# Performance work log

Hardware: AMD Instinct MI355X
Metric: run time of the kernel (lower is better)

The kernel has to match this reference:

```python
import math
import jax
import jax.numpy as jnp
from jax import lax
import numpy as np

D_MODEL = 2048
BATCH = 1
SEQ = 8192
DEPTH = 4

HEAD_DIM = 128
MIX_HEADS = D_MODEL // HEAD_DIM
FOX_HEADS = MIX_HEADS // 4
SWA_HEADS = MIX_HEADS // 2
SWA_KV_HEADS = SWA_HEADS // 4
GLA_HEADS = MIX_HEADS - FOX_HEADS - SWA_HEADS
GLA_DK = HEAD_DIM // 2
GLA_DV = HEAD_DIM
GLA_GATE_RANK = 16
GLA_TAU = 16.0
GLA_CHUNK = 64
MIX_WIDTH = MIX_HEADS * HEAD_DIM
Q_BLOCK = 128
SWA_WINDOW = 128
NUM_BUCKETS = 32
T5_MAX_DISTANCE = 128
XATTN_HEADS = 4
MEM_LEN = 256
D_FF = ((8 * D_MODEL // 3 + 255) // 256) * 256
CONV_WIDTH = 3
EPS = 1e-6

IN_SPLITS = (FOX_HEADS * HEAD_DIM, FOX_HEADS * HEAD_DIM, FOX_HEADS * HEAD_DIM, FOX_HEADS,
             SWA_HEADS * HEAD_DIM, SWA_KV_HEADS * HEAD_DIM, SWA_KV_HEADS * HEAD_DIM,
             GLA_HEADS * GLA_DK, GLA_HEADS * GLA_DK, GLA_HEADS * GLA_DV, GLA_HEADS * GLA_DV,
             GLA_GATE_RANK)
IN_COLS = sum(IN_SPLITS)
IN_SPLIT_POINTS = tuple(int(v) for v in np.cumsum(IN_SPLITS)[:-1])


def rms_norm(x, g):
    xf = x.astype(jnp.float32)
    y = xf * lax.rsqrt(jnp.mean(xf * xf, axis=-1, keepdims=True) + EPS)
    return (y * g.astype(jnp.float32)).astype(x.dtype)


def fox_attention(q, k, v, f_logit):
    B, H, T, Dh = q.shape
    nb = T // Q_BLOCK
    c = jnp.cumsum(jax.nn.log_sigmoid(f_logit.astype(jnp.float32)), axis=-1)
    qb = q.reshape(B, H, nb, Q_BLOCK, Dh).transpose(2, 0, 1, 3, 4)
    cb = c.reshape(B, H, nb, Q_BLOCK).transpose(2, 0, 1, 3)
    kpos = jnp.arange(T)
    scale = Dh ** -0.5

    def block(args):
        qi, ci, i = args
        s = jnp.einsum('bhqd,bhkd->bhqk', qi, k).astype(jnp.float32) * scale
        s = s + ci[..., None] - c[:, :, None, :]
        qpos = i * Q_BLOCK + jnp.arange(Q_BLOCK)
        s = jnp.where(kpos[None, :] <= qpos[:, None], s, -jnp.inf)
        p = jax.nn.softmax(s, axis=-1).astype(v.dtype)
        return jnp.einsum('bhqk,bhkd->bhqd', p, v)

    o = lax.map(block, (qb, cb, jnp.arange(nb)))
    return o.transpose(1, 2, 0, 3, 4).reshape(B, H, T, Dh)


def t5_bucket(rel):
    n = jnp.maximum(rel, 0)
    max_exact = NUM_BUCKETS // 2
    nf = jnp.maximum(n, 1).astype(jnp.float32)
    large = max_exact + (jnp.log(nf / max_exact) / math.log(T5_MAX_DISTANCE / max_exact)
                         * (NUM_BUCKETS - max_exact)).astype(jnp.int32)
    large = jnp.minimum(large, NUM_BUCKETS - 1)
    return jnp.where(n < max_exact, n, large)


def swa_attention(q, k, v, sinks, t5_bias):
    B, Hq, T, Dh = q.shape
    Hkv = k.shape[1]
    G = Hq // Hkv
    W = SWA_WINDOW
    nb = T // W
    qb = q.reshape(B, Hkv, G, nb, W, Dh)

    def band(a):
        ab = a.reshape(B, Hkv, nb, W, Dh)
        prev = jnp.pad(ab[:, :, :-1], ((0, 0), (0, 0), (1, 0), (0, 0), (0, 0)))
        return jnp.concatenate([prev, ab], axis=3)

    kb, vb = band(k), band(v)
    s = jnp.einsum('bhgnqd,bhnkd->bhgnqk', qb, kb).astype(jnp.float32) * (Dh ** -0.5)
    i = jnp.arange(W)
    j = jnp.arange(2 * W)
    rel = (W + i)[:, None] - j[None, :]
    bias = t5_bias[t5_bucket(rel)].astype(jnp.float32)
    bias = jnp.transpose(bias, (2, 0, 1)).reshape(Hkv, G, 1, W, 2 * W)
    s = s + bias
    in_window = (rel >= 0) & (rel < W)
    blk = jnp.arange(nb)
    valid = in_window[None] & ((blk[:, None, None] > 0) | (j[None, None, :] >= W))
    s = jnp.where(valid, s, -jnp.inf)
    sink = jnp.broadcast_to(sinks.astype(jnp.float32).reshape(1, Hkv, G, 1, 1, 1), s.shape[:-1] + (1,))
    p = jax.nn.softmax(jnp.concatenate([s, sink], axis=-1), axis=-1)[..., :-1].astype(v.dtype)
    o = jnp.einsum('bhgnqk,bhnkd->bhgnqd', p, vb)
    return o.reshape(B, Hq, T, Dh)


def gla_chunked(q, k, v, log_a):
    B, H, T, dk = q.shape
    dv = v.shape[-1]
    C = GLA_CHUNK
    nc = T // C
    f32 = jnp.float32
    qc = (q.astype(f32) * (dk ** -0.5)).reshape(B, H, nc, C, dk)
    kc = k.astype(f32).reshape(B, H, nc, C, dk)
    vc = v.astype(f32).reshape(B, H, nc, C, dv)
    gc = log_a.astype(f32).reshape(B, H, nc, C, dk)
    b = jnp.cumsum(gc, axis=3)
    b_last = b[:, :, :, -1:, :]
    q_t = qc * jnp.exp(b)
    k_t = kc * jnp.exp(-b)
    k_end = kc * jnp.exp(b_last - b)
    causal = jnp.tril(jnp.ones((C, C), dtype=bool))
    A = jnp.where(causal, jnp.einsum('bhnqd,bhnkd->bhnqk', q_t, k_t), 0.0)
    o_intra = jnp.einsum('bhnqk,bhnkd->bhnqd', A, vc)
    kv = jnp.einsum('bhnkd,bhnke->bhnde', k_end, vc)
    decay = jnp.exp(b_last[:, :, :, 0, :])

    def step(S, inp):
        dec, kv_n = inp
        return dec[..., None] * S + kv_n, S

    S0 = jnp.zeros((B, H, dk, dv), f32)
    _, S_prev = lax.scan(step, S0, (jnp.moveaxis(decay, 2, 0), jnp.moveaxis(kv, 2, 0)))
    S_prev = jnp.moveaxis(S_prev, 0, 2)
    o_inter = jnp.einsum('bhnqd,bhnde->bhnqe', q_t, S_prev)
    return (o_intra + o_inter).reshape(B, H, T, dv).astype(v.dtype)


def hybrid_mixer(xn, w_in, b_f, sinks, t5_bias, w_gate, b_gate, gla_g, w_out):
    B, T, _ = xn.shape
    proj = xn @ w_in
    (fq, fk, fv, ff, sq, sk, sv, gq, gk, gv, gr, glr) = jnp.split(proj, IN_SPLIT_POINTS, axis=-1)

    def heads(a, n):
        return a.reshape(B, T, n, -1).transpose(0, 2, 1, 3)

    def merge(a):
        return a.transpose(0, 2, 1, 3).reshape(B, T, -1)

    o_fox = fox_attention(heads(fq, FOX_HEADS), heads(fk, FOX_HEADS), heads(fv, FOX_HEADS),
                          (ff + b_f).transpose(0, 2, 1))
    o_swa = swa_attention(heads(sq, SWA_HEADS), heads(sk, SWA_KV_HEADS), heads(sv, SWA_KV_HEADS),
                          sinks, t5_bias)
    log_a = jax.nn.log_sigmoid((glr @ w_gate + b_gate).astype(jnp.float32)) / GLA_TAU
    o_gla = gla_chunked(heads(gq, GLA_HEADS), heads(gk, GLA_HEADS), heads(gv, GLA_HEADS),
                        heads(log_a, GLA_HEADS))
    o_gla = merge(rms_norm(o_gla, gla_g)) * jax.nn.silu(gr)
    o = jnp.concatenate([merge(o_fox), merge(o_swa), o_gla], axis=-1)
    return o @ w_out


def cross_attention(xn, memn, wq, wkv, wo):
    B, T, _ = xn.shape
    M = memn.shape[1]
    q = (xn @ wq).reshape(B, T, XATTN_HEADS, HEAD_DIM)
    k, v = jnp.split((memn @ wkv).reshape(B, M, 2 * XATTN_HEADS, HEAD_DIM), 2, axis=2)
    s = jnp.einsum('bthd,bmhd->bhtm', q, k).astype(jnp.float32) * (HEAD_DIM ** -0.5)
    p = jax.nn.softmax(s, axis=-1).astype(v.dtype)
    o = jnp.einsum('bhtm,bmhd->bthd', p, v).reshape(B, T, XATTN_HEADS * HEAD_DIM)
    return o @ wo


def conv_ffn(xn, w_up, conv_w, conv_b, w_down):
    T = xn.shape[1]
    u = xn @ w_up
    up = jnp.pad(u, ((0, 0), (CONV_WIDTH - 1, 0), (0, 0)))
    uc = conv_b + conv_w[CONV_WIDTH - 1] * u
    for j in range(CONV_WIDTH - 1):
        uc = uc + conv_w[j] * up[:, j:j + T]
    gate, val = jnp.split(uc, 2, axis=-1)
    return (jax.nn.silu(gate) * val) @ w_down


def setup_inputs(seed: int = 0) -> dict:
    key = jax.random.key(seed)
    ks = jax.random.split(key, 24)
    nrm = jax.random.normal
    f32 = jnp.float32
    XW = XATTN_HEADS * HEAD_DIM
    return {
        'x': nrm(ks[0], (BATCH, SEQ, D_MODEL), f32),
        'mem': nrm(ks[1], (BATCH, MEM_LEN, D_MODEL), f32),
        'w_in': nrm(ks[2], (DEPTH, D_MODEL, IN_COLS), f32) * D_MODEL ** -0.5,
        'b_fox_f': 3.0 + 0.5 * nrm(ks[3], (DEPTH, FOX_HEADS), f32),
        'swa_sinks': 0.5 * nrm(ks[4], (DEPTH, SWA_HEADS), f32),
        't5_bias': 0.5 * nrm(ks[5], (NUM_BUCKETS, SWA_HEADS), f32),
        'w_gla_gate': nrm(ks[6], (DEPTH, GLA_GATE_RANK, GLA_HEADS * GLA_DK), f32) * GLA_GATE_RANK ** -0.5,
        'b_gla_gate': 0.1 * nrm(ks[7], (DEPTH, GLA_HEADS * GLA_DK), f32),
        'gla_norm': 1.0 + 0.02 * nrm(ks[8], (DEPTH, GLA_DV), f32),
        'w_mix_out': nrm(ks[9], (DEPTH, MIX_WIDTH, D_MODEL), f32) * MIX_WIDTH ** -0.5,
        'norm_mix': 1.0 + 0.02 * nrm(ks[10], (DEPTH, D_MODEL), f32),
        'norm_xattn': 1.0 + 0.02 * nrm(ks[11], (DEPTH, D_MODEL), f32),
        'norm_mem': 1.0 + 0.02 * nrm(ks[12], (DEPTH, D_MODEL), f32),
        'wq_x': nrm(ks[13], (DEPTH, D_MODEL, XW), f32) * D_MODEL ** -0.5,
        'wkv_x': nrm(ks[14], (DEPTH, D_MODEL, 2 * XW), f32) * D_MODEL ** -0.5,
        'wo_x': nrm(ks[15], (DEPTH, XW, D_MODEL), f32) * XW ** -0.5,
        'norm_ffn': 1.0 + 0.02 * nrm(ks[16], (DEPTH, D_MODEL), f32),
        'w_up': nrm(ks[17], (DEPTH, D_MODEL, 2 * D_FF), f32) * D_MODEL ** -0.5,
        'conv_w': nrm(ks[18], (DEPTH, CONV_WIDTH, 2 * D_FF), f32) * CONV_WIDTH ** -0.5,
        'conv_b': 0.02 * nrm(ks[19], (DEPTH, 2 * D_FF), f32),
        'w_down': nrm(ks[20], (DEPTH, D_FF, D_MODEL), f32) * D_FF ** -0.5,
        'final_norm': 1.0 + 0.02 * nrm(ks[21], (D_MODEL,), f32),
    }


def reference(x, mem, w_in, b_fox_f, swa_sinks, t5_bias, w_gla_gate, b_gla_gate, gla_norm,
              w_mix_out, norm_mix, norm_xattn, norm_mem, wq_x, wkv_x, wo_x, norm_ffn,
              w_up, conv_w, conv_b, w_down, final_norm):
    h = x
    for l in range(DEPTH):
        h = h + hybrid_mixer(rms_norm(h, norm_mix[l]), w_in[l], b_fox_f[l], swa_sinks[l], t5_bias,
                             w_gla_gate[l], b_gla_gate[l], gla_norm[l], w_mix_out[l])
        h = h + cross_attention(rms_norm(h, norm_xattn[l]), rms_norm(mem, norm_mem[l]),
                                wq_x[l], wkv_x[l], wo_x[l])
        h = h + conv_ffn(rms_norm(h, norm_ffn[l]), w_up[l], conv_w[l], conv_b[l], w_down[l])
    return rms_norm(h, final_norm)
```

## Files before the change

### kernel.hip

```cpp
#include <hip/hip_runtime.h>
#include <hip/hip_cooperative_groups.h>
#include <cstdio>
#include <cstdint>
namespace cg = cooperative_groups;

#define LAS __attribute__((address_space(3)))
typedef unsigned short bf16_t;
typedef short bf16x8 __attribute__((ext_vector_type(8)));
typedef float f32x4 __attribute__((ext_vector_type(4)));
typedef float f32x16 __attribute__((ext_vector_type(16)));
typedef unsigned u32x4 __attribute__((ext_vector_type(4)));
typedef unsigned u32x2 __attribute__((ext_vector_type(2)));

constexpr int T_ = 8192, D_ = 2048, L_ = 4, FF_ = 5632, INC = 4628, MEM_ = 256;
constexpr int NP = 3584;
constexpr int PJ_FQ = 0, PJ_FK = 512, PJ_SQ = 1024, PJ_SK = 2048, PJ_GQ = 2304, PJ_GK = 2560, PJ_GR = 2816, PJ_GT = 3328;
constexpr int VT_F = 0, VT_S = 512, VT_G = 768, NVT = 1280;
constexpr int NWIN = NP + NVT;
constexpr float EPS = 1e-6f, LOG2E = 1.4426950408889634f;
constexpr float NEG = -1e30f;

constexpr size_t MiB = 1ull << 20;
constexpr size_t SZ_WIN = (size_t)NWIN * D_ * 2, SZ_WOUT = (size_t)D_ * D_ * 2, SZ_WQ = 512ull * D_ * 2, SZ_WKV = 1024ull * D_ * 2,
                 SZ_WO = (size_t)D_ * 512 * 2, SZ_WUP = 2ull * FF_ * D_ * 2, SZ_WDN = (size_t)D_ * FF_ * 2;
// ... 19 lines not shown
constexpr size_t WS_C = WS_DEC + 1 * MiB;
constexpr size_t WS_END = WS_C + 1 * MiB;

constexpr int LDS_BYTES = 147456;

struct Params {
    const float *x, *mem, *w_in, *b_fox_f, *swa_sinks, *t5_bias, *w_gla_gate, *b_gla_gate, *gla_norm, *w_mix_out, *norm_mix, *norm_xattn, *norm_mem,
        *wq_x, *wkv_x, *wo_x, *norm_ffn, *w_up, *conv_w, *conv_b, *w_down, *final_norm;
    float* out; unsigned char* ws;
};

__device__ __forceinline__ unsigned cvt_pk_bf16(float lo, float hi) { unsigned r; asm("v_cvt_pk_bf16_f32 %0, %1, %2" : "=v"(r) : "v"(lo), "v"(hi)); return r; }
__device__ __forceinline__ float bf2f(unsigned short b) { return __uint_as_float((unsigned)b << 16); }
__device__ __forceinline__ float bflo(unsigned w) { return __uint_as_float(w << 16); }
__device__ __forceinline__ float bfhi(unsigned w) { return __uint_as_float(w & 0xffff0000u); }
__device__ __forceinline__ float logsig(float x) { return fminf(x, 0.f) - __logf(1.f + __expf(-fabsf(x))); }
__device__ __forceinline__ float ex2(float x) { return __builtin_amdgcn_exp2f(x); }
__device__ __forceinline__ bf16x8 pack8(float a0, float a1, float a2, float a3, float a4, float a5, float a6, float a7) {
    u32x4 w; w.x = cvt_pk_bf16(a0, a1); w.y = cvt_pk_bf16(a2, a3); w.z = cvt_pk_bf16(a4, a5); w.w = cvt_pk_bf16(a6, a7);
    return __builtin_bit_cast(bf16x8, w);
}
__device__ __forceinline__ float shx(float v, int off, int lane) { return __int_as_float(__builtin_amdgcn_ds_bpermute((lane ^ off) << 2, __float_as_int(v))); }
__device__ __forceinline__ float xmax(float v) { const auto r = __builtin_amdgcn_permlane32_swap(__float_as_uint(v), __float_as_uint(v), false, false); return fmaxf(__uint_as_float(r[0]), __uint_as_float(r[1])); }
__device__ __forceinline__ float xsum(float v) { const auto r = __builtin_amdgcn_permlane32_swap(__float_as_uint(v), __float_as_uint(v), false, false); return __uint_as_float(r[0]) + __uint_as_float(r[1]); }
#define MFMA32(a, b, c) __builtin_amdgcn_mfma_f32_32x32x16_bf16((a), (b), (c), 0, 0, 0)

struct AB { const char* A; const char* B; };
namespace pg8 {
constexpr int BM = 256, BK = 64, HALF = 128, HTB = HALF * BK * 2, STAGE_BYTES = 8 * HTB;
__host__ __device__ __forceinline__ int lds_byte(int r, int c) { const int st = (r >> 4) * 2 + (c >> 5), rr = r & 15, cc = c & 31, ob = rr * 64 + cc * 2; return st * 1024 + (ob ^ (((ob >> 9) & 1) << 5)); }
__host__ __device__ __forceinline__ void stage_rc(int b, int& R, int& C) { const int st = b / 1024, sb = b % 1024, swz = sb ^ (((sb >> 9) & 1) << 5); R = (st >> 1) * 16 + swz / 64; C = (st & 1) * 32 + (swz % 64) / 2; }
__host__ __device__ __forceinline__ int perm32(int rho) { const int n = rho >> 4, i = rho & 15; return 8 * (i >> 2) + 4 * n + (i & 3); }

template <class Epi, class Sched, bool APERM = false>
__device__ __forceinline__ void gemm_phase(LAS unsigned char* lds, const int tid_in, const int K, const Sched& S, const Epi& E) {
    typedef typename Sched::Unit Unit;
    int tid = tid_in; asm volatile("" : "+v"(tid));
    const int wid = __builtin_amdgcn_readfirstlane(tid >> 6), lane = tid & 63, wr = wid >> 2, wc = wid & 3, fr = lane & 15, fq = lane >> 4;
    const int nt = K / BK;
    unsigned voffA[2], voffB[2];
#pragma unroll
    for (int i = 0; i < 2; ++i) { int R, C; stage_rc(tid * 16 + i * 8192, R, C); const int Rb = Epi::PERM ? ((R & ~31) + perm32(R & 31)) : R;
        const int Ra = APERM ? (128 * (R >> 6) + 8 * (R & 15) + ((R >> 4) & 3)) : R;
        voffA[i] = (unsigned)(Ra * K + C) * 2u; voffB[i] = (unsigned)(Rb * K + C) * 2u; }
    const size_t kstep = (size_t)(BK * 2);
    const size_t hstep = (size_t)HALF * K * 2;
    const size_t hstepA = APERM ? (size_t)4 * K * 2 : hstep;
    const unsigned ldsw = (unsigned)wid * 1024u;
    const int aoff = lds_byte(wr * 64 + fr, fq * 8), boff = lds_byte(wc * 32 + fr, fq * 8);
#define PG8_SA(b, h) (((b) * 2 + (h)) * HTB)
#define PG8_SB(b, h) ((4 + (b) * 2 + (h)) * HTB)
#define PG8_STAGE(bufoff, gbase, voff) do { _Pragma("unroll") for (int _i = 0; _i < 2; ++_i) \
        __builtin_amdgcn_global_load_lds((const unsigned*)((const char*)(gbase) + (voff)[_i]), (LAS unsigned*)(lds + (bufoff) + ldsw + _i * 8192), 16, 0, 0); } while (0)
#define PG8_LDA(dst, b, h) do { _Pragma("unroll") for (int m = 0; m < 4; ++m) _Pragma("unroll") for (int k = 0; k < 2; ++k) dst[m][k] = *(const LAS bf16x8*)(lds + PG8_SA(b, h) + aoff + m * 2048 + k * 1024); } while (0)
#define PG8_LDB(dst, b, h) do { _Pragma("unroll") for (int n = 0; n < 2; ++n) _Pragma("unroll") for (int k = 0; k < 2; ++k) dst[n][k] = *(const LAS bf16x8*)(lds + PG8_SB(b, h) + boff + n * 2048 + k * 1024); } while (0)
#define PG8_MMA(ai, bj, At, Bt) do { __builtin_amdgcn_s_setprio(1); _Pragma("unroll") for (int m = 0; m < 4; ++m) _Pragma("unroll") for (int n = 0; n < 2; ++n) _Pragma("unroll") for (int k = 0; k < 2; ++k) \
        acc[ai][bj][m][n] = __builtin_amdgcn_mfma_f32_16x16x32_bf16(Bt[n][k], At[m][k], acc[ai][bj][m][n], 0, 0, 0); __builtin_amdgcn_s_setprio(0); } while (0)
#define PG8_WAIT_V(n) asm volatile("s_waitcnt vmcnt(" #n ")" ::: "memory")
#define PG8_WAIT_L(n) asm volatile("s_waitcnt lgkmcnt(" #n ")" ::: "memory")
#define PG8_BAR __builtin_amdgcn_s_barrier()
#define PG8_SCHED __builtin_amdgcn_sched_barrier(0)
    AB cur, nxt; int ui = 0;
    if (!S.next(0, cur)) return;
    f32x4 acc[2][2][4][2];
#pragma unroll
    for (int a = 0; a < 2; ++a)
#pragma unroll
        for (int b = 0; b < 2; ++b)
#pragma unroll
            for (int m = 0; m < 4; ++m)
#pragma unroll
                for (int n = 0; n < 2; ++n) acc[a][b][m][n] = (f32x4){0.f, 0.f, 0.f, 0.f};
    bf16x8 At[4][2], B0[2][2], B1[2][2];
    const char* cA = cur.A; const char* cB = cur.B;
    PG8_STAGE(PG8_SB(0, 0), cB, voffB); PG8_STAGE(PG8_SB(0, 1), cB + hstep, voffB); PG8_STAGE(PG8_SA(0, 0), cA, voffA); PG8_STAGE(PG8_SA(0, 1), cA + hstepA, voffA);
    if (wr == 1) PG8_BAR;
    PG8_WAIT_V(2); PG8_BAR;
    PG8_STAGE(PG8_SB(1, 0), cB + kstep, voffB); PG8_STAGE(PG8_SA(1, 0), cA + kstep, voffA); PG8_STAGE(PG8_SB(1, 1), cB + hstep + kstep, voffB);
    PG8_WAIT_V(6); PG8_BAR;
    for (;;) {
        const bool has_next = S.next(ui + 1, nxt);
        const char* nA = has_next ? nxt.A : cA; const char* nB = has_next ? nxt.B : cB;
        for (int t = 0; t < nt; t += 2) {
            const bool last = (t == nt - 2);
            const char* a1 = cA + (size_t)(t + 1) * kstep;
            const char* a2 = last ? nA : cA + (size_t)(t + 2) * kstep; const char* b2 = last ? nB : cB + (size_t)(t + 2) * kstep;
            const char* a3 = a2 + kstep; const char* b3 = b2 + kstep;
            PG8_LDB(B0, 0, 0); PG8_LDB(B1, 0, 1); PG8_SCHED; PG8_LDA(At, 0, 0); PG8_STAGE(PG8_SA(1, 1), a1 + hstepA, voffA);
            PG8_WAIT_V(8); PG8_WAIT_L(0); PG8_BAR; PG8_MMA(0, 0, At, B0); PG8_MMA(0, 1, At, B1); PG8_BAR; PG8_SCHED;
            PG8_LDA(At, 0, 1); PG8_STAGE(PG8_SB(0, 0), b2, voffB); PG8_STAGE(PG8_SB(0, 1), b2 + hstep, voffB); PG8_STAGE(PG8_SA(0, 0), a2, voffA);
            PG8_WAIT_V(8); PG8_WAIT_L(0); PG8_BAR; PG8_MMA(1, 0, At, B0); PG8_MMA(1, 1, At, B1); PG8_BAR; PG8_SCHED;
            PG8_LDB(B0, 1, 0); PG8_LDB(B1, 1, 1); PG8_SCHED; PG8_LDA(At, 1, 0); PG8_STAGE(PG8_SA(0, 1), a2 + hstepA, voffA);
            PG8_WAIT_V(8); PG8_WAIT_L(0); PG8_BAR; PG8_MMA(0, 0, At, B0); PG8_MMA(0, 1, At, B1); PG8_BAR; PG8_SCHED;
            PG8_LDA(At, 1, 1); PG8_STAGE(PG8_SB(1, 0), b3, voffB); PG8_STAGE(PG8_SB(1, 1), b3 + hstep, voffB); PG8_STAGE(PG8_SA(1, 0), a3, voffA);
            PG8_WAIT_V(8); PG8_WAIT_L(0); PG8_BAR; PG8_MMA(1, 0, At, B0); PG8_MMA(1, 1, At, B1); PG8_BAR; PG8_SCHED;
        }
        if (wr == 0) PG8_BAR;
        { const Unit fu = S.full(ui); E(acc, fu, wr, wc, fr, fq); }
        if (!has_next) break;
#pragma unroll
        for (int a = 0; a < 2; ++a)
#pragma unroll
            for (int b = 0; b < 2; ++b)
#pragma unroll
                for (int m = 0; m < 4; ++m)
#pragma unroll
                    for (int n = 0; n < 2; ++n) acc[a][b][m][n] = (f32x4){0.f, 0.f, 0.f, 0.f};
        cur = nxt; cA = nA; cB = nB; ++ui;
        if (wr == 1) PG8_BAR;
    }
    PG8_WAIT_V(0);
    PG8_BAR;
#undef PG8_SA
#undef PG8_SB
#undef PG8_STAGE
#undef PG8_LDA
#undef PG8_LDB
#undef PG8_MMA
#undef PG8_WAIT_V
#undef PG8_WAIT_L
#undef PG8_BAR
#undef PG8_SCHED
}
}

typedef unsigned long long u64;
constexpr float SSQ_SCALE = 16777216.f, SSQ_INV = 1.f / (16777216.f * 2048.f);
__device__ __forceinline__ float u64f(u64 q) { return (float)(unsigned)(q >> 32) * 4294967296.f + (float)(unsigned)q; }
struct GU { bf16_t* out; const u64* sc; float* gates; int ldc; int mode; };

struct EpiB {
    static constexpr bool PERM = true;
    __device__ __forceinline__ void operator()(const f32x4 (&acc)[2][2][4][2], const GU& u, int wr, int wc, int fr, int fq) const {
        const int r0 = wr * 64 + fr, c0 = wc * 32 + 8 * fq;
        f32x4 cs[2][2];
#pragma unroll
        for (int bj = 0; bj < 2; ++bj)
#pragma unroll
            for (int n = 0; n < 2; ++n) {
                if (u.mode == 2) { const u64* q = u.sc + c0 + bj * 128 + 4 * n;
                    cs[bj][n] = (f32x4){rsqrtf(u64f(q[0]) * SSQ_INV + EPS), rsqrtf(u64f(q[1]) * SSQ_INV + EPS), rsqrtf(u64f(q[2]) * SSQ_INV + EPS), rsqrtf(u64f(q[3]) * SSQ_INV + EPS)}; }
                else cs[bj][n] = (f32x4){1.f, 1.f, 1.f, 1.f};
            }
        float rsv[2][4];
        if (u.mode == 1) { u64 q_[2][4];
#pragma unroll
            for (int ai = 0; ai < 2; ++ai)
#pragma unroll
                for (int m = 0; m < 4; ++m) q_[ai][m] = u.sc[r0 + ai * 128 + m * 16];
#pragma unroll
            for (int ai = 0; ai < 2; ++ai)
#pragma unroll
                for (int m = 0; m < 4; ++m) rsv[ai][m] = rsqrtf(u64f(q_[ai][m]) * SSQ_INV + EPS);
        } else {
#pragma unroll
            for (int ai = 0; ai < 2; ++ai)
#pragma unroll
                for (int m = 0; m < 4; ++m) rsv[ai][m] = 1.f;
        }
#pragma unroll
        for (int ai = 0; ai < 2; ++ai)
#pragma unroll
            for (int m = 0; m < 4; ++m) {
                const int row = r0 + ai * 128 + m * 16;
                const float rs = rsv[ai][m];
                bf16_t* rowp = u.out + (size_t)row * u.ldc + c0;
#pragma unroll
                for (int bj = 0; bj < 2; ++bj) {
                    f32x4 v0 = acc[ai][bj][m][0] * cs[bj][0] * rs, v1 = acc[ai][bj][m][1] * cs[bj][1] * rs;
                    u32x4 w; w.x = cvt_pk_bf16(v0[0], v0[1]); w.y = cvt_pk_bf16(v0[2], v0[3]); w.z = cvt_pk_bf16(v1[0], v1[1]); w.w = cvt_pk_bf16(v1[2], v1[3]);
                    *(u32x4*)(rowp + bj * 128) = w;
                    if (bj == 0 && u.gates != nullptr && wc == 0) { float* gp = u.gates + (size_t)row * 32 + 8 * fq; *(f32x4*)gp = v0; *(f32x4*)(gp + 4) = v1; }
                }
            }
    }
};

__device__ __forceinline__ void tile_order(int wgid, int nM, int nN, int& pm, int& pn) {
    const int nwg = nM * nN; { const int q = nwg / 8, r = nwg % 8, xcd = wgid % 8, off = wgid / 8; wgid = (xcd < r ? xcd * (q + 1) : r * (q + 1) + (xcd - r) * q) + off; }
    const int nig = 8 * nN, gid = wgid / nig, fm = gid * 8, gsz = (nM - fm) < 8 ? (nM - fm) : 8;
    pm = fm + ((wgid % nig) % gsz); pn = (wgid % nig) / gsz;
}

struct SchedIn {
    typedef GU Unit;
    unsigned char* ws; int l, nkv, G, c;
    __device__ __forceinline__ bool next(int i, AB& u) const {
        int Lx = i * G + c;
        const char* hb = (const char*)(ws + WS_HB); const char* wt = (const char*)(ws + WS_W + (size_t)l * SZ_LAYER + OF_WIN);
        if (Lx < 448) { int pm, pn; tile_order(Lx, 32, 14, pm, pn); u.A = hb + (size_t)pm * 256 * D_ * 2; u.B = wt + (size_t)pn * 256 * D_ * 2; return true; }
        Lx -= 448;
        if (Lx < 160) { const int pm = Lx % 5, pn = Lx / 5; u.A = wt + (size_t)(NP + pm * 256) * D_ * 2; u.B = hb + (size_t)pn * 256 * D_ * 2; return true; }
        Lx -= 160;
        if (Lx < nkv) { const int lk = Lx >> 2, j = Lx & 3; const char* w = (const char*)(ws + WS_W + OF_WKV + (size_t)lk * SZ_LAYER); const char* memb = (const char*)(ws + WS_MEMB);
            if (j < 2) { u.A = memb; u.B = w + (size_t)j * 256 * D_ * 2; } else { u.A = w + (size_t)(512 + (j - 2) * 256) * D_ * 2; u.B = memb; }
            return true; }
        return false;
    }
    __device__ __forceinline__ GU full(int i) const {
        GU u; int Lx = i * G + c; const u64* ssq = (const u64*)(ws + WS_SSQ) + (3 * l) * T_;
        if (Lx < 448) { int pm, pn; tile_order(Lx, 32, 14, pm, pn);
            u.out = (bf16_t*)(ws + WS_PROJ) + (size_t)pm * 256 * NP + pn * 256; u.sc = ssq + pm * 256;
            u.gates = (pn == 13) ? (float*)(ws + WS_GATES) + (size_t)pm * 256 * 32 : nullptr; u.ldc = NP; u.mode = 1; return u; }
        Lx -= 448;
        if (Lx < 160) { const int pm = Lx % 5, pn = Lx / 5;
            u.out = (bf16_t*)(ws + WS_VT) + (size_t)pm * 256 * T_ + pn * 256; u.sc = ssq + pn * 256; u.gates = nullptr; u.ldc = T_; u.mode = 2; return u; }
        Lx -= 160;
        { const int lk = Lx >> 2, j = Lx & 3; u.sc = nullptr; u.gates = nullptr; u.mode = 0;
            if (j < 2) { u.out = (bf16_t*)(ws + WS_KX) + (size_t)lk * 256 * 512 + j * 256; u.ldc = 512; }
            else { u.out = (bf16_t*)(ws + WS_VXT) + (size_t)lk * 512 * 256 + (size_t)(j - 2) * 256 * 256; u.ldc = 256; } }
        return u;
    }
};
struct SchedRow {
    typedef GU Unit;
    const char* A; const char* B; bf16_t* out; const u64* ssq; int nM, nN, K, G, c;
    __device__ __forceinline__ bool next(int i, AB& u) const {
        const int Lx = i * G + c; if (Lx >= nM * nN) return false;
        int pm, pn; tile_order(Lx, nM, nN, pm, pn);
        u.A = A + (size_t)pm * 256 * K * 2; u.B = B + (size_t)pn * 256 * K * 2; return true;
    }
    __device__ __forceinline__ GU full(int i) const {
        GU u; const int Lx = i * G + c; int pm, pn; tile_order(Lx, nM, nN, pm, pn);
        u.out = out + (size_t)pm * 256 * (nN * 256) + pn * 256; u.sc = ssq + pm * 256; u.gates = nullptr; u.ldc = nN * 256; u.mode = 1; return u;
    }
};
struct RU { int pm, pn; };
struct SchedR {
    typedef RU Unit;
    const char* A; const char* B; int K, G, c;
    __device__ __forceinline__ bool next(int i, AB& u) const {
        const int Lx = i * G + c; if (Lx >= 256) return false;
        u.A = A + (size_t)(Lx & 31) * 256 * K * 2; u.B = B + (size_t)(Lx >> 5) * 256 * K * 2; return true;
    }
    __device__ __forceinline__ RU full(int i) const { const int Lx = i * G + c; RU u; u.pm = Lx & 31; u.pn = Lx >> 5; return u; }
};
struct EpiR {
    static constexpr bool PERM = true;
    bf16_t* hb; u64* ssq; LAS float* red;
    __device__ __forceinline__ void operator()(const f32x4 (&acc)[2][2][4][2], const RU& u, int wr, int wc, int fr, int fq) const {
        const int col0 = u.pn * 256 + wc * 32 + 8 * fq, ln_ = fq * 16 + fr;
        u32x4 bb[2][4][2];
        float sqv[2][4];
#pragma unroll
        for (int ai = 0; ai < 2; ++ai)
#pragma unroll
            for (int m = 0; m < 4; ++m) { const bf16_t* rp = hb + (size_t)(u.pm * 256 + ai * 128 + wr * 64 + m * 16 + fr) * D_ + col0; bb[ai][m][0] = *(const u32x4*)rp; bb[ai][m][1] = *(const u32x4*)(rp + 128); }
#pragma unroll
        for (int ai = 0; ai < 2; ++ai)
#pragma unroll
            for (int m = 0; m < 4; ++m) {
                const int row = u.pm * 256 + ai * 128 + wr * 64 + m * 16 + fr; float sq = 0.f;
                bf16_t* rp = hb + (size_t)row * D_ + col0;
#pragma unroll
                for (int bj = 0; bj < 2; ++bj) {
                    const u32x4 b = bb[ai][m][bj];
                    const f32x4 v0 = acc[ai][bj][m][0] + (f32x4){bflo(b.x), bfhi(b.x), bflo(b.y), bfhi(b.y)};
                    const f32x4 v1 = acc[ai][bj][m][1] + (f32x4){bflo(b.z), bfhi(b.z), bflo(b.w), bfhi(b.w)};
                    u32x4 w; w.x = cvt_pk_bf16(v0[0], v0[1]); w.y = cvt_pk_bf16(v0[2], v0[3]); w.z = cvt_pk_bf16(v1[0], v1[1]); w.w = cvt_pk_bf16(v1[2], v1[3]);
                    *(u32x4*)(rp + bj * 128) = w;
                    sq += ((v0[0] * v0[0] + v0[1] * v0[1]) + (v0[2] * v0[2] + v0[3] * v0[3])) + ((v1[0] * v1[0] + v1[1] * v1[1]) + (v1[2] * v1[2] + v1[3] * v1[3]));
                }
                sqv[ai][m] = sq;
            }
#pragma unroll
        for (int ai = 0; ai < 2; ++ai)
#pragma unroll
            for (int m = 0; m < 4; ++m) sqv[ai][m] += shx(sqv[ai][m], 16, ln_);
#pragma unroll
        for (int ai = 0; ai < 2; ++ai)
#pragma unroll
            for (int m = 0; m < 4; ++m) { const float t = xsum(sqv[ai][m]); if (fq == 0) red[wc * 256 + ai * 128 + wr * 64 + m * 16 + fr] = t; }
        asm volatile("s_waitcnt lgkmcnt(0)" ::: "memory"); __builtin_amdgcn_s_barrier(); asm volatile("" ::: "memory");
        { const int t_ = (wr * 4 + wc) * 64 + ln_;
          if (t_ < 256) atomicAdd(ssq + u.pm * 256 + t_, (u64)__float2ull_rn(((red[t_] + red[256 + t_]) + (red[512 + t_] + red[768 + t_])) * SSQ_SCALE)); }
    }
};


struct CU2 { int pm, pn; };
struct SchedUp {
    typedef CU2 Unit;
    unsigned char* ws; int l, G, c;
    __device__ __forceinline__ bool next(int i, AB& u) const {
        const int Lx = i * G + c; if (Lx >= 33 * 44) return false;
        int pm, pn; tile_order(Lx, 33, 44, pm, pn);
        u.A = (const char*)(ws + WS_HB) + ((long)pm * 254 - 2) * (D_ * 2); u.B = (const char*)(ws + WS_W + (size_t)l * SZ_LAYER + OF_WUP) + (size_t)pn * 256 * D_ * 2; return true;
    }
    __device__ __forceinline__ CU2 full(int i) const { const int Lx = i * G + c; CU2 u; tile_order(Lx, 33, 44, u.pm, u.pn); return u; }
};
__device__ __forceinline__ float dpp_ror1(float v) { return __int_as_float(__builtin_amdgcn_mov_dpp(__float_as_int(v), 0x121, 0xF, 0xF, true)); }
__device__ __forceinline__ float dpp_ror2(float v) { return __int_as_float(__builtin_amdgcn_mov_dpp(__float_as_int(v), 0x122, 0xF, 0xF, true)); }
struct EpiC {
    static constexpr bool PERM = true;
    const Params& p; unsigned char* ws; int l; LAS float* hal;
    __device__ __forceinline__ void operator()(const f32x4 (&acc)[2][2][4][2], const CU2& u, int wr, int wc, int fr_, int fq_) const {
        int ln0 = (int)__builtin_amdgcn_mbcnt_hi(~0u, __builtin_amdgcn_mbcnt_lo(~0u, 0u)); asm volatile("" : "+v"(ln0)); const int fr = ln0 & 15, fq = ln0 >> 4;
        int cl = 32 * wc + 8 * fq, rb = 128 * wr + 8 * fr; asm volatile("" : "+v"(cl), "+v"(rb));
        const int t0 = 254 * u.pm - 2, tb = t0 + rb;
        const u64* ssq = (const u64*)(ws + WS_SSQ) + (3 * l + 2) * T_; const float* cw = p.conv_w + (size_t)l * 3 * 2 * FF_; const float* cb = p.conv_b + (size_t)l * 2 * FF_; bf16_t* act = (bf16_t*)(ws + WS_ACT);
        float rsv[8];
        { u64 q_[8];
#pragma unroll
          for (int j = 0; j < 8; ++j) q_[j] = ssq[(unsigned)(tb + j) < (unsigned)T_ ? tb + j : 0];
#pragma unroll
// ... 254 lines not shown
#pragma unroll
        for (int i = 0; i < 16; ++i) acc[i] = 0.f;
        bf16x8 vfr[2][2]; f32x4 sfr[4][2];
#pragma unroll
        for (int sb = 0; sb < 2; ++sb)
#pragma unroll
            for (int kk2 = 0; kk2 < 2; ++kk2) vfr[sb][kk2] = *(const bf16x8*)(vT + (size_t)(VT_G + hh * 128 + 32 * dvb + r) * T_ + t0 + 32 * sb + 16 * kk2 + 8 * h2);
        { const float* sp_ = kvb + ((size_t)(hh * 128 + n) * 128 + 32 * dvb + r) * 64 + 8 * h2;
#pragma unroll
          for (int ks = 0; ks < 4; ++ks) { sfr[ks][0] = *(const f32x4*)(sp_ + 16 * ks); sfr[ks][1] = *(const f32x4*)(sp_ + 16 * ks + 4); } }
#pragma unroll
        for (int sb = 0; sb < 2; ++sb) {
            if (sb <= tb) {
                f32x16 sa;
#pragma unroll
                for (int i = 0; i < 16; ++i) sa[i] = 0.f;
#pragma unroll
                for (int ks = 0; ks < 4; ++ks) { const bf16x8 a = *(const LAS bf16x8*)(KT + (32 * sb + pr) * 72 + 16 * ks + 8 * h2); sa = MFMA32(a, qfr[ks], sa); }
#pragma unroll
                for (int i = 0; i < 16; ++i) { const int sl = 32 * sb + (i & 7) + 8 * h2 + 16 * (i >> 3); if (sl > tt) sa[i] = 0.f; }
#pragma unroll
                for (int kk2 = 0; kk2 < 2; ++kk2) {
                    const bf16x8 pfr = pack8(sa[8 * kk2], sa[8 * kk2 + 1], sa[8 * kk2 + 2], sa[8 * kk2 + 3], sa[8 * kk2 + 4], sa[8 * kk2 + 5], sa[8 * kk2 + 6], sa[8 * kk2 + 7]);
                    acc = MFMA32(vfr[sb][kk2], pfr, acc);
                }
            }
        }
#pragma unroll
        for (int ks = 0; ks < 4; ++ks) {
            const f32x4 s0 = sfr[ks][0], s1 = sfr[ks][1];
            const bf16x8 a = pack8(s0[0], s0[1], s0[2], s0[3], s1[0], s1[1], s1[2], s1[3]);
            acc = MFMA32(a, qfr[ks], acc);
        }
        u32x2 gwv[4]; f32x4 gnq[4];
        { const bf16_t* grp_ = proj + (size_t)(t0 + tt) * NP + PJ_GR + hh * 128; const float* gn_ = p.gla_norm + l * 128;
#pragma unroll
          for (int g = 0; g < 4; ++g) { const int dv = 32 * dvb + 8 * g + 4 * h2; gwv[g] = *(const u32x2*)(grp_ + dv); gnq[g] = *(const f32x4*)(gn_ + dv); } }
        float part = 0.f;
#pragma unroll
        for (int i = 0; i < 16; ++i) part += acc[i] * acc[i];
        part += shx(part, 32, lane);
        if (h2 == 0) ss[tt * 4 + dvb] = part;
        __syncthreads();
        const float tot = (ss[tt * 4] + ss[tt * 4 + 1]) + (ss[tt * 4 + 2] + ss[tt * 4 + 3]);
        const float rstd = rsqrtf(tot * (1.f / 128.f) + EPS);
        bf16_t* op = (bf16_t*)(ws + WS_O) + (size_t)(t0 + tt) * D_ + 1536 + hh * 128;
        const bf16_t* grp = proj + (size_t)(t0 + tt) * NP + PJ_GR + hh * 128;
        const float* gn = p.gla_norm + l * 128;
#pragma unroll
        for (int g = 0; g < 4; ++g) {
            const int dv = 32 * dvb + 8 * g + 4 * h2;
            const u32x2 gw = gwv[g]; const f32x4 gnv = gnq[g];
            const float g0 = bflo(gw.x), g1 = bfhi(gw.x), g2 = bflo(gw.y), g3 = bfhi(gw.y);
            const float v0 = acc[4 * g] * rstd * gnv[0] * (g0 * __builtin_amdgcn_rcpf(1.f + __expf(-g0))), v1 = acc[4 * g + 1] * rstd * gnv[1] * (g1 * __builtin_amdgcn_rcpf(1.f + __expf(-g1)));
            const float v2 = acc[4 * g + 2] * rstd * gnv[2] * (g2 * __builtin_amdgcn_rcpf(1.f + __expf(-g2))), v3 = acc[4 * g + 3] * rstd * gnv[3] * (g3 * __builtin_amdgcn_rcpf(1.f + __expf(-g3)));
            u32x2 wv; wv.x = cvt_pk_bf16(v0, v1); wv.y = cvt_pk_bf16(v2, v3); *(u32x2*)(op + dv) = wv;
        }
        __syncthreads();
    }
}

__device__ __forceinline__ int inmap(int nd) {
    if (nd < 1024) return nd;
    if (nd < 2048) return 1540 + nd - 1024;
    if (nd < 2304) return 2564 + nd - 2048;
    if (nd < 2560) return 3076 + nd - 2304;
    if (nd < 2816) return 3332 + nd - 2560;
    if (nd < 3328) return 4100 + nd - 2816;
    if (nd < 3332) return 1536 + nd - 3328;
    if (nd < 3348) return 4612 + nd - 3332;
    if (nd < 3584) return -1;
    if (nd < 4096) return 1024 + nd - 3584;
    if (nd < 4352) return 2820 + nd - 4096;
    return 3588 + nd - 4352;
}
__device__ __forceinline__ int upmap(int nd) { const int pn = nd >> 8, q = nd & 255; return q < 128 ? 128 * pn + q : FF_ + 128 * pn + (q - 128); }
template <int MAPK>
__device__ __forceinline__ void transpose_item(const float* W, int K, int N, int ND, bf16_t* WT, const float* g, LAS float* scr, int item, int lane) {
    const int nblk = ND / 64, kb = item / nblk, nb = item % nblk, k0 = 64 * kb, n0 = 64 * nb;
    const int c4 = (lane & 15) * 4, kr = lane >> 4;
    int src = n0 + c4; if (MAPK == 1) src = inmap(src); if (MAPK == 2) src = upmap(src);
    f32x4 vv[16];
#pragma unroll
    for (int i = 0; i < 16; ++i) { const int kk = 4 * i + kr;
        vv[i] = (f32x4){0.f, 0.f, 0.f, 0.f};
// ... 208 lines not shown
                if (cc < 64) {
                    const int u = cc + 128;
                    const int v = u - 128, hh = v >> 4, e = (v & 15) * 512 + tid, dk = tid & 63;
                    float* kp = KVB + (size_t)hh * 128 * 8192 + e; const float* dp = DEC + (size_t)hh * 128 * 64 + dk;
                    float S = 0.f;
                    for (int n0 = 0; n0 < 128; n0 += 32) {
                        float kvv[32], dd[32];
#pragma unroll
                        for (int j = 0; j < 32; ++j) { kvv[j] = kp[(size_t)(n0 + j) * 8192]; dd[j] = dp[(n0 + j) * 64]; }
#pragma unroll
                        for (int j = 0; j < 32; ++j) { kp[(size_t)(n0 + j) * 8192] = S; S = dd[j] * S + kvv[j]; }
                    }
                }
                for (int si = 0; si < (cc < 64 ? 1 : 3); ++si) {
                    const int su = cc < 64 ? cc : 64 + (cc - 64) * 3 + si;
                    const int v = su, kvh = v >> 7, n = (v >> 1) & 63, pr = v & 1;
                    const int hl = wave >> 2, qh = kvh * 4 + pr * 2 + hl, tq0 = 128 * n + 32 * (wave & 3), t_row = tq0 + (lane & 31);
                    attn_unit<1>(lds, tid, PROJ + (size_t)t_row * NP + PJ_SQ + qh * 128, PROJ + PJ_SK + kvh * 128, NP, VT + (size_t)(VT_S + kvh * 128) * T_, T_,
                                 (2 * n - 2) < 0 ? 0 : (2 * n - 2), 2 * n + 2, t_row, tq0, nullptr, p.swa_sinks[l * 8 + qh] * LOG2E, 1.f, t5 + qh * 128,
                                 O + (size_t)t_row * D_ + 512 + qh * 128);
                }
            }
        }
        GSYNC;
        if (PH(4)) REPS(4) { PHB for (int u = c; u < 512; u += G) gla_unit<1>(lds, tid, p, l, u >> 7, u & 127); }
        GSYNC;
        if (PH(5)) { PHB
            SchedR S{(const char*)O, (const char*)(WL + OF_WOUT), D_, G, c};
            EpiR E{HB, ssq + (3 * l + 1) * T_, (LAS float*)(lds + 131072)};
            pg8::gemm_phase<EpiR, SchedR>(lds, tid, D_, S, E);
        }
        GSYNC;
        if (PH(6)) REPS(6) { PHB
            SchedRow S{(const char*)HB, (const char*)(WL + OF_WQ), QX, ssq + (3 * l + 1) * T_, 32, 2, D_, G, c};
            EpiB E;
            pg8::gemm_phase<EpiB, SchedRow>(lds, tid, D_, S, E);
        }
        GSYNC;
        if (PH(7)) REPS(7) { PHB for (int u = c; u < 128; u += G) {
            const int hd = u & 3, qb = u >> 2, tq0 = 256 * qb + 32 * wave, t_row = tq0 + (lane & 31);
            attn_unit<2>(lds, tid, QX + (size_t)t_row * 512 + hd * 128, KX + (size_t)l * 256 * 512 + hd * 128, 512, VXT + (size_t)l * 512 * 256 + (size_t)hd * 128 * 256, 256,
                         0, 4, t_row, tq0, nullptr, NEG, 0.f, nullptr, XO + (size_t)t_row * 512 + hd * 128);
        } }
        GSYNC;
        if (PH(8)) { PHB
            SchedR S{(const char*)XO, (const char*)(WL + OF_WO), 512, G, c};
            EpiR E{HB, ssq + (3 * l + 2) * T_, (LAS float*)(lds + 131072)};
            pg8::gemm_phase<EpiR, SchedR>(lds, tid, 512, S, E);
        }
        GSYNC;
        if (PH(9)) REPS(9) { PHB
            SchedUp S{ws, l, G, c};
            EpiC E{p, ws, l, (LAS float*)(lds + 131072)};
            pg8::gemm_phase<EpiC, SchedUp, true>(lds, tid, D_, S, E);
        }
        GSYNC;
        if (PH(11)) { PHB
            SchedR S{(const char*)ACT, (const char*)(WL + OF_WDN), FF_, G, c};
            EpiR E{HB, ssq + (3 * l + 3) * T_, (LAS float*)(lds + 131072)};
            pg8::gemm_phase<EpiR, SchedR>(lds, tid, FF_, S, E);
        }
        GSYNC;
    }
    if (PH(12)) { PHB
        const u64* sq = ssq + 12 * T_;
        for (int row = c * 8 + wave; row < T_; row += G * 8) {
            const float rs = rsqrtf(u64f(sq[row]) * SSQ_INV + EPS);
#pragma unroll
            for (int j = 0; j < 8; ++j) { const u32x2 hv = *(const u32x2*)(HB + (size_t)row * D_ + 256 * j + 4 * lane); const f32x4 g = *(const f32x4*)(p.final_norm + 256 * j + 4 * lane);
                *(f32x4*)(p.out + (size_t)row * D_ + 256 * j + 4 * lane) = (f32x4){bflo(hv.x), bfhi(hv.x), bflo(hv.y), bfhi(hv.y)} * rs * g; }
        }
    }
}

extern "C" void kernel_launch(void* const* d_in, const int* in_sizes, int n_in, void* d_out, int out_size, void* d_ws, size_t ws_size, hipStream_t stream) {
    static int grid = 0;
// ... 21 lines not shown
```

Baseline: 4.316 ms.

## Fuse cross-attention Q projection with attention per head, dropping a grid sync

The cross-attention Q projection now runs with a new scheduler that assigns one 256-row by 128-column (single-head) tile per workgroup, using a half-N MMA variant and an epilogue mode that skips the unused column block. The same workgroup then runs the cross-attention for that head and row block right away, which removes one grid-wide sync and its phase boundary. It also shortens the residual-epilogue sum-of-squares reduction to per-row shuffles and reloads GLA gate and norm values late instead of keeping them in registers. The trade-off is wasted B-tile staging in the half-N GEMM, and the fused path assumes at least 128 workgroups are present to cover all units.

Measured after the change: 4.270 ms. About the same (-1.1%).

```diff
diff --git a/kernel.hip b/kernel.hip
--- a/kernel.hip
+++ b/kernel.hip
@@ -75,7 +75,7 @@
 __host__ __device__ __forceinline__ void stage_rc(int b, int& R, int& C) { const int st = b / 1024, sb = b % 1024, swz = sb ^ (((sb >> 9) & 1) << 5); R = (st >> 1) * 16 + swz / 64; C = (st & 1) * 32 + (swz % 64) / 2; }
 __host__ __device__ __forceinline__ int perm32(int rho) { const int n = rho >> 4, i = rho & 15; return 8 * (i >> 2) + 4 * n + (i & 3); }
 
-template <class Epi, class Sched, bool APERM = false>
+template <class Epi, class Sched, bool APERM = false, bool HALFN = false>
 __device__ __forceinline__ void gemm_phase(LAS unsigned char* lds, const int tid_in, const int K, const Sched& S, const Epi& E) {
     typedef typename Sched::Unit Unit;
     int tid = tid_in; asm volatile("" : "+v"(tid));
@@ -130,13 +130,13 @@
             const char* a2 = last ? nA : cA + (size_t)(t + 2) * kstep; const char* b2 = last ? nB : cB + (size_t)(t + 2) * kstep;
             const char* a3 = a2 + kstep; const char* b3 = b2 + kstep;
             PG8_LDB(B0, 0, 0); PG8_LDB(B1, 0, 1); PG8_SCHED; PG8_LDA(At, 0, 0); PG8_STAGE(PG8_SA(1, 1), a1 + hstepA, voffA);
-            PG8_WAIT_V(8); PG8_WAIT_L(0); PG8_BAR; PG8_MMA(0, 0, At, B0); PG8_MMA(0, 1, At, B1); PG8_BAR; PG8_SCHED;
+            PG8_WAIT_V(8); PG8_WAIT_L(0); PG8_BAR; PG8_MMA(0, 0, At, B0); if constexpr (!HALFN) PG8_MMA(0, 1, At, B1); PG8_BAR; PG8_SCHED;
             PG8_LDA(At, 0, 1); PG8_STAGE(PG8_SB(0, 0), b2, voffB); PG8_STAGE(PG8_SB(0, 1), b2 + hstep, voffB); PG8_STAGE(PG8_SA(0, 0), a2, voffA);
-            PG8_WAIT_V(8); PG8_WAIT_L(0); PG8_BAR; PG8_MMA(1, 0, At, B0); PG8_MMA(1, 1, At, B1); PG8_BAR; PG8_SCHED;
+            PG8_WAIT_V(8); PG8_WAIT_L(0); PG8_BAR; PG8_MMA(1, 0, At, B0); if constexpr (!HALFN) PG8_MMA(1, 1, At, B1); PG8_BAR; PG8_SCHED;
             PG8_LDB(B0, 1, 0); PG8_LDB(B1, 1, 1); PG8_SCHED; PG8_LDA(At, 1, 0); PG8_STAGE(PG8_SA(0, 1), a2 + hstepA, voffA);
-            PG8_WAIT_V(8); PG8_WAIT_L(0); PG8_BAR; PG8_MMA(0, 0, At, B0); PG8_MMA(0, 1, At, B1); PG8_BAR; PG8_SCHED;
+            PG8_WAIT_V(8); PG8_WAIT_L(0); PG8_BAR; PG8_MMA(0, 0, At, B0); if constexpr (!HALFN) PG8_MMA(0, 1, At, B1); PG8_BAR; PG8_SCHED;
             PG8_LDA(At, 1, 1); PG8_STAGE(PG8_SB(1, 0), b3, voffB); PG8_STAGE(PG8_SB(1, 1), b3 + hstep, voffB); PG8_STAGE(PG8_SA(1, 0), a3, voffA);
-            PG8_WAIT_V(8); PG8_WAIT_L(0); PG8_BAR; PG8_MMA(1, 0, At, B0); PG8_MMA(1, 1, At, B1); PG8_BAR; PG8_SCHED;
+            PG8_WAIT_V(8); PG8_WAIT_L(0); PG8_BAR; PG8_MMA(1, 0, At, B0); if constexpr (!HALFN) PG8_MMA(1, 1, At, B1); PG8_BAR; PG8_SCHED;
         }
         if (wr == 0) PG8_BAR;
         { const Unit fu = S.full(ui); E(acc, fu, wr, wc, fr, fq); }
@@ -181,12 +181,12 @@
         for (int bj = 0; bj < 2; ++bj)
 #pragma unroll
             for (int n = 0; n < 2; ++n) {
-                if (u.mode == 2) { const u64* q = u.sc + c0 + bj * 128 + 4 * n;
+                if ((u.mode & 3) == 2) { const u64* q = u.sc + c0 + bj * 128 + 4 * n;
                     cs[bj][n] = (f32x4){rsqrtf(u64f(q[0]) * SSQ_INV + EPS), rsqrtf(u64f(q[1]) * SSQ_INV + EPS), rsqrtf(u64f(q[2]) * SSQ_INV + EPS), rsqrtf(u64f(q[3]) * SSQ_INV + EPS)}; }
                 else cs[bj][n] = (f32x4){1.f, 1.f, 1.f, 1.f};
             }
         float rsv[2][4];
-        if (u.mode == 1) { u64 q_[2][4];
+        if ((u.mode & 3) == 1) { u64 q_[2][4];
 #pragma unroll
             for (int ai = 0; ai < 2; ++ai)
 #pragma unroll
@@ -210,6 +210,7 @@
                 bf16_t* rowp = u.out + (size_t)row * u.ldc + c0;
 #pragma unroll
                 for (int bj = 0; bj < 2; ++bj) {
+                    if (bj == 1 && (u.mode & 8)) continue;
                     f32x4 v0 = acc[ai][bj][m][0] * cs[bj][0] * rs, v1 = acc[ai][bj][m][1] * cs[bj][1] * rs;
                     u32x4 w; w.x = cvt_pk_bf16(v0[0], v0[1]); w.y = cvt_pk_bf16(v0[2], v0[3]); w.z = cvt_pk_bf16(v1[0], v1[1]); w.w = cvt_pk_bf16(v1[2], v1[3]);
                     *(u32x4*)(rowp + bj * 128) = w;
@@ -268,6 +269,16 @@
         u.out = out + (size_t)pm * 256 * (nN * 256) + pn * 256; u.sc = ssq + pm * 256; u.gates = nullptr; u.ldc = nN * 256; u.mode = 1; return u;
     }
 };
+struct SchedQH {
+    typedef GU Unit;
+    unsigned char* ws; int l, G, c;
+    __device__ __forceinline__ bool next(int i, AB& u) const {
+        const int Lx = i * G + c; if (Lx >= 128) return false;
+        u.A = (const char*)(ws + WS_HB) + (size_t)(Lx & 31) * 256 * D_ * 2; u.B = (const char*)(ws + WS_W + (size_t)l * SZ_LAYER + OF_WQ) + (size_t)(Lx >> 5) * 128 * D_ * 2; return true;
+    }
+    __device__ __forceinline__ GU full(int i) const { const int Lx = i * G + c, pm = Lx & 31, pq = Lx >> 5; GU u;
+        u.out = (bf16_t*)(ws + WS_QX) + (size_t)pm * 256 * 512 + pq * 128; u.sc = (const u64*)(ws + WS_SSQ) + (3 * l + 1) * T_ + pm * 256; u.gates = nullptr; u.ldc = 512; u.mode = 1 | 8; return u; }
+};
 struct RU { int pm, pn; };
 struct SchedR {
     typedef RU Unit;
@@ -284,7 +295,6 @@
     __device__ __forceinline__ void operator()(const f32x4 (&acc)[2][2][4][2], const RU& u, int wr, int wc, int fr, int fq) const {
         const int col0 = u.pn * 256 + wc * 32 + 8 * fq, ln_ = fq * 16 + fr;
         u32x4 bb[2][4][2];
-        float sqv[2][4];
 #pragma unroll
         for (int ai = 0; ai < 2; ++ai)
 #pragma unroll
@@ -304,16 +314,9 @@
                     *(u32x4*)(rp + bj * 128) = w;
                     sq += ((v0[0] * v0[0] + v0[1] * v0[1]) + (v0[2] * v0[2] + v0[3] * v0[3])) + ((v1[0] * v1[0] + v1[1] * v1[1]) + (v1[2] * v1[2] + v1[3] * v1[3]));
                 }
-                sqv[ai][m] = sq;
-            }
-#pragma unroll
-        for (int ai = 0; ai < 2; ++ai)
-#pragma unroll
-            for (int m = 0; m < 4; ++m) sqv[ai][m] += shx(sqv[ai][m], 16, ln_);
-#pragma unroll
-        for (int ai = 0; ai < 2; ++ai)
-#pragma unroll
-            for (int m = 0; m < 4; ++m) { const float t = xsum(sqv[ai][m]); if (fq == 0) red[wc * 256 + ai * 128 + wr * 64 + m * 16 + fr] = t; }
+                sq += shx(sq, 16, ln_); sq += shx(sq, 32, ln_);
+                if (fq == 0) red[wc * 256 + ai * 128 + wr * 64 + m * 16 + fr] = sq;
+            }
         asm volatile("s_waitcnt lgkmcnt(0)" ::: "memory"); __builtin_amdgcn_s_barrier(); asm volatile("" ::: "memory");
         { const int t_ = (wr * 4 + wc) * 64 + ln_;
           if (t_ < 256) atomicAdd(ssq + u.pm * 256 + t_, (u64)__float2ull_rn(((red[t_] + red[256 + t_]) + (red[512 + t_] + red[768 + t_])) * SSQ_SCALE)); }
@@ -634,10 +637,6 @@
             const bf16x8 a = pack8(s0[0], s0[1], s0[2], s0[3], s1[0], s1[1], s1[2], s1[3]);
             acc = MFMA32(a, qfr[ks], acc);
         }
-        u32x2 gwv[4]; f32x4 gnq[4];
-        { const bf16_t* grp_ = proj + (size_t)(t0 + tt) * NP + PJ_GR + hh * 128; const float* gn_ = p.gla_norm + l * 128;
-#pragma unroll
-          for (int g = 0; g < 4; ++g) { const int dv = 32 * dvb + 8 * g + 4 * h2; gwv[g] = *(const u32x2*)(grp_ + dv); gnq[g] = *(const f32x4*)(gn_ + dv); } }
         float part = 0.f;
 #pragma unroll
         for (int i = 0; i < 16; ++i) part += acc[i] * acc[i];
@@ -652,7 +651,7 @@
 #pragma unroll
         for (int g = 0; g < 4; ++g) {
             const int dv = 32 * dvb + 8 * g + 4 * h2;
-            const u32x2 gw = gwv[g]; const f32x4 gnv = gnq[g];
+            const u32x2 gw = *(const u32x2*)(grp + dv); const f32x4 gnv = *(const f32x4*)(gn + dv);
             const float g0 = bflo(gw.x), g1 = bfhi(gw.x), g2 = bflo(gw.y), g3 = bfhi(gw.y);
             const float v0 = acc[4 * g] * rstd * gnv[0] * (g0 * __builtin_amdgcn_rcpf(1.f + __expf(-g0))), v1 = acc[4 * g + 1] * rstd * gnv[1] * (g1 * __builtin_amdgcn_rcpf(1.f + __expf(-g1)));
             const float v2 = acc[4 * g + 2] * rstd * gnv[2] * (g2 * __builtin_amdgcn_rcpf(1.f + __expf(-g2))), v3 = acc[4 * g + 3] * rstd * gnv[3] * (g3 * __builtin_amdgcn_rcpf(1.f + __expf(-g3)));
@@ -927,16 +926,16 @@
         }
         GSYNC;
         if (PH(6)) REPS(6) { PHB
-            SchedRow S{(const char*)HB, (const char*)(WL + OF_WQ), QX, ssq + (3 * l + 1) * T_, 32, 2, D_, G, c};
+            SchedQH S{ws, l, G, c};
             EpiB E;
-            pg8::gemm_phase<EpiB, SchedRow>(lds, tid, D_, S, E);
-        }
-        GSYNC;
-        if (PH(7)) REPS(7) { PHB for (int u = c; u < 128; u += G) {
-            const int hd = u & 3, qb = u >> 2, tq0 = 256 * qb + 32 * wave, t_row = tq0 + (lane & 31);
-            attn_unit<2>(lds, tid, QX + (size_t)t_row * 512 + hd * 128, KX + (size_t)l * 256 * 512 + hd * 128, 512, VXT + (size_t)l * 512 * 256 + (size_t)hd * 128 * 256, 256,
-                         0, 4, t_row, tq0, nullptr, NEG, 0.f, nullptr, XO + (size_t)t_row * 512 + hd * 128);
-        } }
+            pg8::gemm_phase<EpiB, SchedQH, false, true>(lds, tid, D_, S, E);
+            if (c < 128) {
+                asm volatile("s_waitcnt vmcnt(0)" ::: "memory"); __syncthreads();
+                const int hd = c >> 5, qb = c & 31, tq0 = 256 * qb + 32 * wave, t_row = tq0 + (lane & 31);
+                attn_unit<2>(lds, tid, QX + (size_t)t_row * 512 + hd * 128, KX + (size_t)l * 256 * 512 + hd * 128, 512, VXT + (size_t)l * 512 * 256 + (size_t)hd * 128 * 256, 256,
+                             0, 4, t_row, tq0, nullptr, NEG, 0.f, nullptr, XO + (size_t)t_row * 512 + hd * 128);
+            }
+        }
         GSYNC;
         if (PH(8)) { PHB
             SchedR S{(const char*)XO, (const char*)(WL + OF_WO), 512, G, c};
```
